# Performance work log

Measured on AMD Instinct MI355X. Metric: run time of the kernel, lower is better.

The kernel has to match this reference:

```python
import math
import jax
import jax.numpy as jnp
from jax import lax
import numpy as np

D_MODEL = 1024
BATCH = 16
SEQ = 2048
DEPTH = 2
DEC_BATCH = 2
DEC_SEQ = 16384

BRANCH_W = 512
N_BRANCH = 3
HY_W = BRANCH_W
HY_ORDER = 2
HY_SHORT = 3
HY_EMB = 33
HY_FILTER_HIDDEN = 64
HY_FAST_PCT = 0.3
HY_SLOW_PCT = 1.5
HY_TARGET = 1e-2
MLA_HEADS = 4
MLA_NOPE = 128
MLA_ROPE = 64
MLA_V = 128
MLA_Q_LORA = 256
MLA_KV_LORA = 128
ROPE_THETA = 10000.0
Q_BLOCK = 128
GDN_HEADS = 4
GDN_DK = 128
GDN_DV = 128
GDN_CONV = 3
GDN_CHUNK = 64
D_FF = -(-8 * D_MODEL // (3 * 256)) * 256
NORM_EPS = 1e-6

IN_SIZES = (
    (HY_ORDER + 1) * HY_W,
    MLA_Q_LORA,
    MLA_KV_LORA + MLA_ROPE,
    GDN_HEADS * (2 * GDN_DK + GDN_DV),
    GDN_HEADS * GDN_DV,
    2 * GDN_HEADS,
    2 * GDN_HEADS,
    N_BRANCH * D_MODEL,
)
D_IN = sum(IN_SIZES)


def rms_norm(x, g):
    xf = x.astype(jnp.float32)
    y = xf * lax.rsqrt(jnp.mean(xf * xf, axis=-1, keepdims=True) + NORM_EPS)
    return (y * g.astype(jnp.float32)).astype(x.dtype)


def centred_dwconv(x, w):
    k = w.shape[0]
    p = k // 2
    L = x.shape[1]
    xp = jnp.pad(x, ((0, 0), (p, p), (0, 0)))
    out = xp[:, 0:L] * w[0]
    for i in range(1, k):
        out = out + xp[:, i:i + L] * w[i]
    return out


def hyena_filter_bank(L, w1, b1, freq, w2, b2, w3):
    f32 = jnp.float32
    t = jnp.linspace(0.0, 1.0, L, dtype=f32)[:, None]
    bands = (HY_EMB - 1) // 2
    wpos = (2.0 * math.pi / L) * jnp.arange(L, dtype=f32)[:, None]
    fr = jnp.linspace(1e-4, bands - 1, bands, dtype=f32)[None, :]
    feats = jnp.concatenate([t, jnp.cos(fr * wpos), -jnp.sin(fr * wpos)], axis=-1)
    freq = freq.astype(f32)
    h = jnp.sin(freq * (feats @ w1.astype(f32) + b1.astype(f32)))
    h = jnp.sin(freq * (h @ w2.astype(f32) + b2.astype(f32)))
    h = (h @ w3.astype(f32)).reshape(L, HY_ORDER, 2, HY_W)
    deltas = jnp.abs(jnp.linspace(math.log(HY_TARGET) / HY_SLOW_PCT,
                                  math.log(HY_TARGET) / HY_FAST_PCT, HY_W, dtype=f32))
    h = h * jnp.exp(-t * deltas)[:, None, None, :]
    fwd = h[:, :, 0]
    bwd = h[1:, :, 1][::-1]
    kern = jnp.concatenate([fwd, jnp.zeros((1, HY_ORDER, HY_W), f32), bwd], axis=0)
    kern = kern / jnp.sum(jnp.abs(kern), axis=0, keepdims=True)
    return jnp.fft.rfft(kern, axis=0)


def hyena_mixer(u, conv_w, conv_b, w1, b1, freq, w2, b2, w3, skip):
    L = u.shape[1]
    u = (centred_dwconv(u, conv_w) + conv_b).astype(jnp.float32)
    x1, x2, v = jnp.split(u, 3, axis=-1)
    kf = hyena_filter_bank(L, w1, b1, freq, w2, b2, w3)
    z = v
    for o, gate in enumerate((x1, x2)):
        zf = jnp.fft.rfft(z, n=2 * L, axis=1)
        conv = jnp.fft.irfft(zf * kf[None, :, o], n=2 * L, axis=1)[:, :L]
        z = gate * (conv + skip[o].astype(jnp.float32) * z)
    return z


def rope_tables(L):
    half = MLA_ROPE // 2
    inv = ROPE_THETA ** (-jnp.arange(half, dtype=jnp.float32) / half)
    ang = jnp.arange(L, dtype=jnp.float32)[:, None] * inv[None, :]
    return jnp.cos(ang), jnp.sin(ang)


def apply_rope(x, cos, sin):
    x1, x2 = jnp.split(x, 2, axis=-1)
    return jnp.concatenate([x1 * cos - x2 * sin, x2 * cos + x1 * sin], axis=-1).astype(x.dtype)


def mla_mixer(q_lat, kv_lat, q_norm, wq_b, kv_norm, wkv_b):
    B, L, _ = q_lat.shape
    q = (rms_norm(q_lat, q_norm) @ wq_b).reshape(B, L, MLA_HEADS, MLA_NOPE + MLA_ROPE)
    q_nope, q_pe = q[..., :MLA_NOPE], q[..., MLA_NOPE:]
    c_kv, k_pe = kv_lat[..., :MLA_KV_LORA], kv_lat[..., MLA_KV_LORA:]
    kv = (rms_norm(c_kv, kv_norm) @ wkv_b).reshape(B, L, MLA_HEADS, MLA_NOPE + MLA_V)
    k_nope, v = kv[..., :MLA_NOPE], kv[..., MLA_NOPE:]
    cos, sin = rope_tables(L)
    q_pe = apply_rope(q_pe, cos[:, None, :], sin[:, None, :])
    k_pe = apply_rope(k_pe, cos, sin)
    scale = (MLA_NOPE + MLA_ROPE) ** -0.5
    nblk = L // Q_BLOCK
    qn_b = jnp.moveaxis(q_nope.reshape(B, nblk, Q_BLOCK, MLA_HEADS, MLA_NOPE), 1, 0)
    qp_b = jnp.moveaxis(q_pe.reshape(B, nblk, Q_BLOCK, MLA_HEADS, MLA_ROPE), 1, 0)

    def attend(args):
        qn, qp = args
        s = (jnp.einsum('bqhd,bkhd->bhqk', qn, k_nope)
             + jnp.einsum('bqhr,bkr->bhqk', qp, k_pe))
        p = jax.nn.softmax(s.astype(jnp.float32) * scale, axis=-1).astype(v.dtype)
        return jnp.einsum('bhqk,bkhd->bqhd', p, v)

    o = lax.map(attend, (qn_b, qp_b))
    return jnp.moveaxis(o, 0, 1).reshape(B, L, MLA_HEADS * MLA_V)


def l2_normalise(x):
    return x * lax.rsqrt(jnp.sum(x * x, axis=-1, keepdims=True) + NORM_EPS)


def chunk_gated_delta(q, k, v, g, beta):
    B, L, H, DK = q.shape
    DV = v.shape[-1]
    C = GDN_CHUNK
    N = L // C

    def chunks(t):
        return jnp.swapaxes(t.reshape(B, N, C, H, t.shape[-1]), 2, 3)

    q, k, v = chunks(q), chunks(k), chunks(v)
    g = jnp.swapaxes(g.reshape(B, N, C, H), 2, 3)
    beta = jnp.swapaxes(beta.reshape(B, N, C, H), 2, 3)
    gc = jnp.cumsum(g, axis=-1)
    idx = jnp.arange(C)
    causal = idx[:, None] >= idx[None, :]
    strict = idx[:, None] > idx[None, :]
    decay_mask = jnp.exp(jnp.where(causal, gc[..., :, None] - gc[..., None, :], -jnp.inf))
    kb = k * beta[..., None]
    vb = v * beta[..., None]
    a_strict = jnp.where(strict, jnp.einsum('bnhid,bnhjd->bnhij', kb, k) * decay_mask, 0.0)
    m = a_strict + jnp.eye(C, dtype=q.dtype)
    rhs = jnp.concatenate([vb, kb * jnp.exp(gc)[..., None]], axis=-1)
    sol = lax.linalg.triangular_solve(m, rhs, left_side=True, lower=True, unit_diagonal=True)
    u, w = sol[..., :DV], sol[..., DV:]
    attn_qk = jnp.einsum('bnhid,bnhjd->bnhij', q, k) * decay_mask
    q_dec = q * jnp.exp(gc)[..., None]
    k_dec = k * jnp.exp(gc[..., -1:] - gc)[..., None]
    chunk_decay = jnp.exp(gc[..., -1])

    def step(S, xs):
        w_c, u_c, qd, kd, aqk, dec = xs
        v_new = u_c - jnp.einsum('bhcd,bhde->bhce', w_c, S)
        o = jnp.einsum('bhcd,bhde->bhce', qd, S) + jnp.einsum('bhij,bhje->bhie', aqk, v_new)
        S = S * dec[..., None, None] + jnp.einsum('bhcd,bhce->bhde', kd, v_new)
        return S, o

    xs = tuple(jnp.moveaxis(t, 1, 0) for t in (w, u, q_dec, k_dec, attn_qk, chunk_decay))
    S0 = jnp.zeros((B, H, DK, DV), q.dtype)
    _, o = lax.scan(step, S0, xs)
    return jnp.transpose(o, (1, 0, 3, 2, 4)).reshape(B, L, H, DV)


def gdn_mixer(qkv, z, b_raw, a_raw, conv_w, a_log, dt_bias, out_norm):
    B, L, _ = qkv.shape
    f32 = jnp.float32
    qkv = jax.nn.silu(centred_dwconv(qkv, conv_w).astype(f32))
    nqk = GDN_HEADS * GDN_DK
    q = l2_normalise(qkv[..., :nqk].reshape(B, L, GDN_HEADS, GDN_DK)) * (GDN_DK ** -0.5)
    k = l2_normalise(qkv[..., nqk:2 * nqk].reshape(B, L, GDN_HEADS, GDN_DK))
    v = qkv[..., 2 * nqk:].reshape(B, L, GDN_HEADS, GDN_DV)
    beta = jax.nn.sigmoid(b_raw.astype(f32)).reshape(B, L, 2, GDN_HEADS)
    g = (-jnp.exp(a_log.astype(f32))
         * jax.nn.softplus(a_raw.astype(f32).reshape(B, L, 2, GDN_HEADS) + dt_bias.astype(f32)))
    o_f = chunk_gated_delta(q, k, v, g[:, :, 0], beta[:, :, 0])
    flip = lambda t: jnp.flip(t, axis=1)
    o_b = flip(chunk_gated_delta(flip(q), flip(k), flip(v), flip(g[:, :, 1]), flip(beta[:, :, 1])))
    o = rms_norm(o_f + o_b, out_norm) * jax.nn.silu(z.astype(f32).reshape(B, L, GDN_HEADS, GDN_DV))
    return o.reshape(B, L, GDN_HEADS * GDN_DV)


def trunk_layer(x, norm_mix_pre, norm_mix_post, norm_ffn_pre, norm_ffn_post, w_in,
                hy_conv_w, hy_conv_b, hy_ffn_w1, hy_ffn_b1, hy_sin_freq, hy_ffn_w2, hy_ffn_b2,
                hy_ffn_w3, hy_skip, mla_q_norm, mla_wq_b, mla_kv_norm, mla_wkv_b,
                gdn_conv_w, gdn_a_log, gdn_dt_bias, gdn_out_norm,
                w_branch, w_out, w_gate, w_up, w_down):
    B, L, _ = x.shape
    dt = x.dtype
    h = rms_norm(x, norm_mix_pre)
    proj = h @ w_in
    points = [int(p) for p in np.cumsum(IN_SIZES)[:-1]]
    hy_in, mla_q, mla_kv, gdn_qkv, gdn_z, gdn_b, gdn_a, gate_logits = jnp.split(proj, points, axis=-1)
    o_hy = hyena_mixer(hy_in, hy_conv_w, hy_conv_b, hy_ffn_w1, hy_ffn_b1, hy_sin_freq,
                       hy_ffn_w2, hy_ffn_b2, hy_ffn_w3, hy_skip)
    o_mla = mla_mixer(mla_q, mla_kv, mla_q_norm, mla_wq_b, mla_kv_norm, mla_wkv_b)
    o_gdn = gdn_mixer(gdn_qkv, gdn_z, gdn_b, gdn_a, gdn_conv_w, gdn_a_log, gdn_dt_bias, gdn_out_norm)
    gates = jax.nn.sigmoid(gate_logits.astype(jnp.float32)).astype(dt).reshape(B, L, N_BRANCH, D_MODEL)
    branches = (o_hy, o_mla, o_gdn)
    merged = gates[:, :, 0] * (branches[0].astype(dt) @ w_branch[0])
    for i in range(1, N_BRANCH):
        merged = merged + gates[:, :, i] * (branches[i].astype(dt) @ w_branch[i])
    x = x + rms_norm(merged @ w_out, norm_mix_post)
    h = rms_norm(x, norm_ffn_pre)
    f = (jax.nn.silu(h @ w_gate) * (h @ w_up)) @ w_down
    return x + rms_norm(f, norm_ffn_post)


def setup_inputs(seed: int = 0) -> dict:
    key = jax.random.key(seed)
    ks = iter(jax.random.split(key, 40))
    f32 = jnp.float32

    def nrm(shape, scale):
        return scale * jax.random.normal(next(ks), shape, f32)

    def gain(shape):
        return 1.0 + 0.05 * jax.random.normal(next(ks), shape, f32)

    D = D_MODEL
    x_prompt = nrm((BATCH, SEQ, D), 1.0)
    x_sample = nrm((DEC_BATCH, DEC_SEQ, D), 1.0)
    a_log = jnp.log(jax.random.uniform(next(ks), (DEPTH, 2, GDN_HEADS), f32, 1.0, 16.0))
    dt0 = jnp.exp(jax.random.uniform(next(ks), (DEPTH, 2, GDN_HEADS), f32,
                                     math.log(1e-3), math.log(1e-1)))
    dt_bias = dt0 + jnp.log(-jnp.expm1(-dt0))
    return {
        "x_prompt": x_prompt,
        "x_sample": x_sample,
        "norm_mix_pre": gain((DEPTH, D)),
        "norm_mix_post": gain((DEPTH, D)),
        "norm_ffn_pre": gain((DEPTH, D)),
        "norm_ffn_post": gain((DEPTH, D)),
# ... rest of the reference not shown
```

## Files before the change

### kernel.hip

```cpp
#include <hip/hip_runtime.h>
#include <hip/hip_cooperative_groups.h>
#include <cstdio>
#include <cmath>
namespace cg = cooperative_groups;

typedef unsigned short bf16;
using bf16x8 = __attribute__((ext_vector_type(8))) short;
using f32x4 = __attribute__((ext_vector_type(4))) float;
#define DI __device__ __forceinline__
#define NTHR 512
#define MFMA16(a, b, c) __builtin_amdgcn_mfma_f32_16x16x32_bf16((a), (b), (c), 0, 0, 0)

constexpr int DM = 1024;
constexpr int T = 32768;
constexpr int DFF = 2816;
constexpr int DIN = 7120;
constexpr float EPS = 1e-6f;

constexpr size_t E_WIN = 4224ull * 1024, E_WGT = 3072ull * 1024, E_WQ = 768ull * 256, E_WKV = 1024ull * 128,
                 E_WBR = 3ull * 1024 * 512, E_WOUT = 1024ull * 1024, E_WGU = 5632ull * 1024, E_WDN = 1024ull * 2816;
constexpr size_t EO_WIN = 0, EO_WGT = EO_WIN + E_WIN, EO_WQ = EO_WGT + E_WGT, EO_WKV = EO_WQ + E_WQ, EO_WBR = EO_WKV + E_WKV,
                 EO_WOUT = EO_WBR + E_WBR, EO_WGU = EO_WOUT + E_WOUT, EO_WDN = EO_WGU + E_WGU, E_WL = EO_WDN + E_WDN;
constexpr size_t OFF_W = 0;
constexpr size_t SZ_WL = E_WL * 2;
// ... 606 lines not shown
      const int cc = ht & 127;
#pragma unroll
      for (int i = 0; i < 64; ++i) {
        float v = bf2f(src[(size_t)(tokb + pos(i)) * 512 + h * 128 + cc]) * bs[i];
        if (ht >= 128) v *= __expf(gcs[i]);
        sol[i] = v;
      }
#pragma unroll
      for (int i = 1; i < 64; ++i) {
        float s0 = sol[i], s1 = 0.f, s2 = 0.f, s3 = 0.f;
#pragma unroll
        for (int m = 0; m < i; ++m) {
          const float t_ = Am[i * 68 + m] * sol[m];
          if ((m & 3) == 0) s0 -= t_; else if ((m & 3) == 1) s1 -= t_; else if ((m & 3) == 2) s2 -= t_; else s3 -= t_;
        }
        sol[i] = (s0 + s1) + (s2 + s3);
      }
      bf16* dst = ((ht < 128) ? CU : CW) + (size_t)item * 8192 + cc;
#pragma unroll
      for (int i = 0; i < 64; ++i) dst[i * 128] = f2bf(sol[i]);
    }
    if (ht < 64) GC[(size_t)item * 64 + ht] = gcs[ht];
    __syncthreads();
  }
}

DI void gdn_scan_item(const Ctx& c, int item) {
  const int tid = otid(), lane = tid & 63, w = tid >> 6;
  const int dvs = item & 3, dir = (item >> 2) & 1, h = (item >> 3) & 3, seq = item >> 5;
  const int L = c.L, NC = L / 64, tokb = seq * L;
  bf16* Wl = (bf16*)c.smem;
  bf16* Ql = Wl + 64 * 136;
  bf16* Ktl = Ql + 64 * 136;
  bf16* AQl = Ktl + 128 * 72;
  bf16* St = AQl + 64 * 72;
  bf16* VNt = St + 32 * 136;
  bf16* VNs = VNt + 32 * 72;
  float* gcs = (float*)(VNs + 32 * 72);
  const bf16* GQ = (const bf16*)(c.ws + OFF_GQ); const bf16* GK = (const bf16*)(c.ws + OFF_GK);
  const float* GC = (const float*)(c.ws + OFF_GC);
  const bf16* CW = (const bf16*)(c.ws + OFF_CW); const bf16* CU = (const bf16*)(c.ws + OFF_CU); const bf16* CAQK = (const bf16*)(c.ws + OFF_CAQK);
  bf16* O = (bf16*)(c.ws + (dir ? OFF_OB : OFF_OF));
  const int citem0 = ((seq * 4 + h) * 2 + dir) * NC;
  const int mi = w >> 1, nj = w & 1;
  const int fr = lane & 15, fq = (lane >> 4) * 8, q4 = (lane >> 4) * 4;
  uint4 rw0, rw1, rq0, rq1, rk0, rk1, ra; float rgc = 0.f; bf16 ru[4];
  const int srow = tid >> 3, sseg = (tid & 7) * 16;
  const int krow = lane, kseg = w * 16;
  const int arow = tid >> 3, aseg = (tid & 7) * 8;
  auto pos = [&](int n, int i) -> int { return dir ? (L - 1 - (n * 64 + i)) : (n * 64 + i); };
  auto prefetch = [&](int n) {
    const size_t ci = (size_t)(citem0 + n);
    const bf16* pw = CW + ci * 8192 + srow * 128 + sseg;
    rw0 = *(const uint4*)pw; rw1 = *(const uint4*)(pw + 8);
    const bf16* pq = GQ + (size_t)(tokb + pos(n, srow)) * 512 + h * 128 + sseg;
    rq0 = *(const uint4*)pq; rq1 = *(const uint4*)(pq + 8);
    const bf16* pk = GK + (size_t)(tokb + pos(n, krow)) * 512 + h * 128 + kseg;
    rk0 = *(const uint4*)pk; rk1 = *(const uint4*)(pk + 8);
    ra = *(const uint4*)(CAQK + ci * 4096 + arow * 64 + aseg);
    if (tid < 64) rgc = GC[ci * 64 + tid];
#pragma unroll
    for (int r = 0; r < 4; ++r) ru[r] = CU[ci * 8192 + (mi * 16 + q4 + r) * 128 + dvs * 32 + nj * 16 + fr];
  };
  auto stage = [&]() {
    *(uint4*)(Wl + srow * 136 + sseg) = rw0; *(uint4*)(Wl + srow * 136 + sseg + 8) = rw1;
    *(uint4*)(Ql + srow * 136 + sseg) = rq0; *(uint4*)(Ql + srow * 136 + sseg + 8) = rq1;
    const unsigned kv[8] = {rk0.x, rk0.y, rk0.z, rk0.w, rk1.x, rk1.y, rk1.z, rk1.w};
#pragma unroll
    for (int e = 0; e < 8; ++e) {
      Ktl[(kseg + 2 * e) * 72 + krow] = (bf16)(kv[e] & 0xffffu);
      Ktl[(kseg + 2 * e + 1) * 72 + krow] = (bf16)(kv[e] >> 16);
    }
    *(uint4*)(AQl + arow * 72 + aseg) = ra;
    if (tid < 64) gcs[tid] = rgc;
  };
  f32x4 S[2];
  S[0] = f32x4{0.f, 0.f, 0.f, 0.f}; S[1] = f32x4{0.f, 0.f, 0.f, 0.f};
  __syncthreads();
  for (int e = tid; e < 32 * 136; e += NTHR) St[e] = 0;
  prefetch(0);
  stage();
  __syncthreads();
  for (int n = 0; n < NC; ++n) {
    float ucur[4];
#pragma unroll
    for (int r = 0; r < 4; ++r) ucur[r] = bf2f(ru[r]);
    if (n + 1 < NC) prefetch(n + 1);
    const float gl = gcs[63];
    {
      f32x4 a1 = f32x4{0.f, 0.f, 0.f, 0.f};
#pragma unroll
      for (int k0 = 0; k0 < 128; k0 += 32) {
        const bf16x8 a = *(const bf16x8*)(Wl + (mi * 16 + fr) * 136 + k0 + fq);
        const bf16x8 b = *(const bf16x8*)(St + (nj * 16 + fr) * 136 + k0 + fq);
        a1 = MFMA16(a, b, a1);
      }
      float vn[4], vs[4];
#pragma unroll
      for (int r = 0; r < 4; ++r) { vn[r] = ucur[r] - a1[r]; vs[r] = vn[r] * __expf(gl - gcs[mi * 16 + q4 + r]); }
      uint2 p; p.x = pack2(vn[0], vn[1]); p.y = pack2(vn[2], vn[3]);
      *(uint2*)(VNt + (nj * 16 + fr) * 72 + mi * 16 + q4) = p;
      p.x = pack2(vs[0], vs[1]); p.y = pack2(vs[2], vs[3]);
      *(uint2*)(VNs + (nj * 16 + fr) * 72 + mi * 16 + q4) = p;
    }
    __syncthreads();
    {
      f32x4 a1 = f32x4{0.f, 0.f, 0.f, 0.f}, a2 = f32x4{0.f, 0.f, 0.f, 0.f};
#pragma unroll
      for (int k0 = 0; k0 < 128; k0 += 32) {
        const bf16x8 a = *(const bf16x8*)(Ql + (mi * 16 + fr) * 136 + k0 + fq);
        const bf16x8 b = *(const bf16x8*)(St + (nj * 16 + fr) * 136 + k0 + fq);
        a1 = MFMA16(a, b, a1);
      }
#pragma unroll
      for (int k0 = 0; k0 < 64; k0 += 32) {
        const bf16x8 a = *(const bf16x8*)(AQl + (mi * 16 + fr) * 72 + k0 + fq);
        const bf16x8 b = *(const bf16x8*)(VNt + (nj * 16 + fr) * 72 + k0 + fq);
        a2 = MFMA16(a, b, a2);
      }
#pragma unroll
      for (int r = 0; r < 4; ++r) {
        const int i = mi * 16 + q4 + r;
        const float o = __expf(gcs[i]) * a1[r] + a2[r];
        O[(size_t)(tokb + pos(n, i)) * 512 + h * 128 + dvs * 32 + nj * 16 + fr] = f2bf(o);
      }
    }
    {
      const float dec = __expf(gl);
#pragma unroll
      for (int jj = 0; jj < 2; ++jj) {
        f32x4 a3 = f32x4{0.f, 0.f, 0.f, 0.f};
#pragma unroll
        for (int k0 = 0; k0 < 64; k0 += 32) {
          const bf16x8 a = *(const bf16x8*)(Ktl + (w * 16 + fr) * 72 + k0 + fq);
          const bf16x8 b = *(const bf16x8*)(VNs + (jj * 16 + fr) * 72 + k0 + fq);
          a3 = MFMA16(a, b, a3);
        }
#pragma unroll
        for (int r = 0; r < 4; ++r) S[jj][r] = dec * S[jj][r] + a3[r];
      }
    }
    __syncthreads();
#pragma unroll
    for (int jj = 0; jj < 2; ++jj) {
      uint2 p; p.x = pack2(S[jj][0], S[jj][1]); p.y = pack2(S[jj][2], S[jj][3]);
      *(uint2*)(St + (jj * 16 + fr) * 136 + w * 16 + q4) = p;
    }
    if (n + 1 < NC) stage();
    __syncthreads();
  }
}

using u32x2 = __attribute__((ext_vector_type(2))) unsigned;
DI void attn_item(const Ctx& c, int item) {
  const int tid = otid(), lane = tid & 63, w = tid >> 6;
  const int L = c.L, nqt = L / 128;
  const int lq = c.logL - 7; const int qt = item & (nqt - 1), h = (item >> lq) & 3, seq = item >> (lq + 2);
  constexpr int KSZ = 64 * 200, VSZ = 128 * 72;
  bf16* Ks = (bf16*)c.smem;
  bf16* Vs = Ks + 2 * KSZ;
  const bf16* Q = (const bf16*)(c.ws + OFF_Q); const bf16* Kb = (const bf16*)(c.ws + OFF_K); const bf16* Vt = (const bf16*)(c.ws + OFF_VT);
  bf16* Og = (bf16*)(c.ws + OFF_OMLA);
  const int fr = lane & 15, fq = (lane >> 4) * 8, q4 = (lane >> 4) * 4;
  const int tq0 = seq * L + qt * 128 + w * 16;
  bf16x8 bq[6];
#pragma unroll
  for (int ks = 0; ks < 6; ++ks) bq[ks] = *(const bf16x8*)(Q + (size_t)(tq0 + fr) * 768 + h * 192 + ks * 32 + fq);
  float m_ = -1e30f, l_ = 0.f;
  f32x4 oacc[8];
#pragma unroll
  for (int d = 0; d < 8; ++d) oacc[d] = f32x4{0.f, 0.f, 0.f, 0.f};
  const float sc = 0.07216878364870322f * 1.4426950408889634f;
  const bf16* Kg = Kb + (size_t)seq * L * 768 + h * 192;
  const bf16* Vg = Vt + (size_t)(seq * 4 + h) * 128 * L;
  int krow[3], kseg[3];
#pragma unroll
  for (int r = 0; r < 3; ++r) { const int idx = tid + NTHR * r; krow[r] = idx / 24; kseg[r] = (idx % 24) * 8; }
  const int vrow0 = tid >> 3, vseg = (tid & 7) * 8;
  u32x4 rk[3], rv[2];
  const int ntile = L >> 6;
#define ATT_LOAD(KT)                                                                                    \
  { _Pragma("unroll") for (int r = 0; r < 3; ++r) rk[r] = *(const u32x4*)(Kg + (size_t)((KT) * 64 + krow[r]) * 768 + kseg[r]); \
    _Pragma("unroll") for (int r = 0; r < 2; ++r) rv[r] = *(const u32x4*)(Vg + (size_t)(vrow0 + 64 * r) * L + (KT) * 64 + vseg); }
#define ATT_STORE(BUF)                                                                                  \
  { _Pragma("unroll") for (int r = 0; r < 3; ++r) *(u32x4*)(Ks + (BUF) * KSZ + krow[r] * 200 + kseg[r]) = rk[r];              \
    _Pragma("unroll") for (int r = 0; r < 2; ++r) *(u32x4*)(Vs + (BUF) * VSZ + (vrow0 + 64 * r) * 72 + vseg) = rv[r]; }
  __syncthreads();
  ATT_LOAD(0)
  ATT_STORE(0)
  if (ntile > 1) ATT_LOAD(1)
  __syncthreads();
  for (int kt = 0; kt < ntile; ++kt) {
    const bf16* ks_ = Ks + (kt & 1) * KSZ; const bf16* vs_ = Vs + (kt & 1) * VSZ;
    f32x4 s[4];
#pragma unroll
    for (int j = 0; j < 4; ++j) s[j] = f32x4{0.f, 0.f, 0.f, 0.f};
#pragma unroll
    for (int ks = 0; ks < 6; ++ks)
#pragma unroll
      for (int j = 0; j < 4; ++j) {
        const bf16x8 a = *(const bf16x8*)(ks_ + (j * 16 + fr) * 200 + ks * 32 + fq);
        s[j] = MFMA16(a, bq[ks], s[j]);
      }
    float mx = s[0][0];
#pragma unroll
    for (int j = 0; j < 4; ++j)
#pragma unroll
      for (int r = 0; r < 4; ++r) mx = fmaxf(mx, s[j][r]);
    mx = fmaxf(mx, __shfl_xor(mx, 16)); mx = fmaxf(mx, __shfl_xor(mx, 32));
    const float mn = fmaxf(m_, mx * sc);
    const float alpha = __builtin_amdgcn_exp2f(m_ - mn);
    m_ = mn;
    float ps = 0.f;
#pragma unroll
    for (int j = 0; j < 4; ++j)
#pragma unroll
      for (int r = 0; r < 4; ++r) { s[j][r] = __builtin_amdgcn_exp2f(s[j][r] * sc - mn); ps += s[j][r]; }
    l_ = l_ * alpha + ps;
#pragma unroll
    for (int d = 0; d < 8; ++d)
#pragma unroll
      for (int r = 0; r < 4; ++r) oacc[d][r] *= alpha;
#pragma unroll
    for (int kk = 0; kk < 2; ++kk) {
      u32x4 pb;
      pb[0] = pack2(s[2 * kk][0], s[2 * kk][1]); pb[1] = pack2(s[2 * kk][2], s[2 * kk][3]);
      pb[2] = pack2(s[2 * kk + 1][0], s[2 * kk + 1][1]); pb[3] = pack2(s[2 * kk + 1][2], s[2 * kk + 1][3]);
      const bf16x8 pbv = __builtin_bit_cast(bf16x8, pb);
#pragma unroll
      for (int d = 0; d < 8; ++d) {
        const bf16* vrow = vs_ + (d * 16 + fr) * 72 + q4;
        const u32x2 lo = *(const u32x2*)(vrow + (2 * kk) * 16), hi = *(const u32x2*)(vrow + (2 * kk + 1) * 16);
        u32x4 av; av[0] = lo[0]; av[1] = lo[1]; av[2] = hi[0]; av[3] = hi[1];
        oacc[d] = MFMA16(__builtin_bit_cast(bf16x8, av), pbv, oacc[d]);
      }
    }
    if (kt + 1 < ntile) ATT_STORE((kt + 1) & 1)
    if (kt + 2 < ntile) ATT_LOAD(kt + 2)
    __syncthreads();
  }
#undef ATT_LOAD
#undef ATT_STORE
  float l = l_;
  l += __shfl_xor(l, 16); l += __shfl_xor(l, 32);
  const float inv = 1.f / l;
#pragma unroll
  for (int d = 0; d < 8; ++d) {
    u32x2 o; o[0] = pack2(oacc[d][0] * inv, oacc[d][1] * inv); o[1] = pack2(oacc[d][2] * inv, oacc[d][3] * inv);
    *(u32x2*)(Og + (size_t)(tq0 + fr) * 512 + h * 128 + d * 16 + q4) = o;
  }
}

typedef float v2f __attribute__((ext_vector_type(2)));
DI v2f vcmul(v2f a, v2f b) { return a.xx * b + a.yy * v2f{-b.y, b.x}; }
DI v2f vcmulc(v2f a, v2f b) { return a.xx * v2f{b.x, -b.y} + a.yy * v2f{b.y, b.x}; }
DI float2 cmul(float2 a, float2 b) { return make_float2(a.x * b.x - a.y * b.y, a.x * b.y + a.y * b.x); }
template <bool INV>
DI void fft_lds(float2* buf_, int L, int logL, int gtid, int NTG) {
  v2f* buf = (v2f*)buf_;
  if (!INV) {
    int s = L >> 1;
    if (logL & 1) {
      const float is2 = 0.5f / (float)s;
#pragma unroll 4
      for (int t = gtid; t < (L >> 1); t += NTG) {
        const int k = t & (s - 1), i = ((t - k) << 1) | k, j = i + s;
        const v2f a = buf[i], b = buf[j];
        const float fr = (float)k * is2;
        const v2f w = v2f{cos2pi(fr), sin2pi(fr)};
        buf[i] = a + b;
        buf[j] = vcmulc(a - b, w);
      }
      __syncthreads();
      s >>= 1;
    }
    for (; s >= 2; s >>= 2) {
      const int S = s >> 1;
      const float i4 = 0.25f / (float)S;
#pragma unroll 4
      for (int t = gtid; t < (L >> 2); t += NTG) {
        const int k = t & (S - 1), base = ((t - k) << 2) | k;
        const v2f a0 = buf[base], a1 = buf[base + S], a2 = buf[base + 2 * S], a3 = buf[base + 3 * S];
        const float fr = (float)k * i4;
        const v2f w1 = v2f{cos2pi(fr), sin2pi(fr)};
        const v2f w2 = vcmul(w1, w1);
        const v2f x0 = a0 + a2;
        const v2f x2 = vcmulc(a0 - a2, w1);
        const v2f x1 = a1 + a3;
        const v2f d13 = vcmulc(a1 - a3, w1);
        const v2f x3 = v2f{d13.y, -d13.x};
        buf[base] = x0 + x1;
        buf[base + S] = vcmulc(x0 - x1, w2);
        buf[base + 2 * S] = x2 + x3;
        buf[base + 3 * S] = vcmulc(x2 - x3, w2);
      }
      __syncthreads();
    }
  } else {
    int S = 1;
    const int nf = logL >> 1;
    for (int f = 0; f < nf; ++f, S <<= 2) {
      const float i4 = 0.25f / (float)S;
#pragma unroll 4
      for (int t = gtid; t < (L >> 2); t += NTG) {
        const int k = t & (S - 1), base = ((t - k) << 2) | k;
        const v2f p0 = buf[base], p1 = buf[base + S], p2 = buf[base + 2 * S], p3 = buf[base + 3 * S];
        const float fr = (float)k * i4;
        const v2f w1 = v2f{cos2pi(fr), sin2pi(fr)};
        const v2f w2 = vcmul(w1, w1);
        const v2f b1 = vcmul(p1, w2), b3 = vcmul(p3, w2);
        const v2f q0 = p0 + b1, q1 = p0 - b1, q2 = p2 + b3, q3 = p2 - b3;
        const v2f c2 = vcmul(q2, w1);
        const v2f t3 = vcmul(q3, w1); const v2f c3 = v2f{-t3.y, t3.x};
        buf[base] = q0 + c2;
        buf[base + 2 * S] = q0 - c2;
        buf[base + S] = q1 + c3;
        buf[base + 3 * S] = q1 - c3;
      }
      __syncthreads();
    }
    if (logL & 1) {
      const int s = L >> 1;
      const float is2 = 0.5f / (float)s;
#pragma unroll 4
      for (int t = gtid; t < (L >> 1); t += NTG) {
        const int k = t & (s - 1), i = ((t - k) << 1) | k, j = i + s;
        const v2f a = buf[i];
        const float fr = (float)k * is2;
        const v2f b = vcmul(buf[j], v2f{cos2pi(fr), sin2pi(fr)});
        buf[i] = a + b;
        buf[j] = a - b;
      }
      __syncthreads();
    }
  }
}

DI void hyena_item(const Ctx& c, int ch, float* red) {
  const int tid = otid(), lane = tid & 63, w = tid >> 6;
  const int L = c.L, logL = c.logL;
  const int G = (L == 2048) ? 4 : 1;
  const int NTG = NTHR / G, grp = tid / NTG, gtid = tid - grp * NTG;
  float2* buf0 = (float2*)c.smem;
  float2* bufg = buf0 + (size_t)grp * L;
  float* w3s = (float*)(c.smem + (size_t)G * L * 8);
  float2* HFB = (float2*)(c.ws + OFF_HYSCR + (size_t)blockIdx.x * SZ_HYSCR_BLK);
  float2* SPEC = HFB + 16384;
  float2* PART = HFB + 3 * 16384 + (size_t)grp * L;
  const bf16* H2t = (const bf16*)(c.ws + OFF_H2 + c.layer * SZ_H2L) + (c.group ? 64 * 2048 : 0);
  const float* w3 = c.in[14] + (size_t)c.layer * 64 * 2048;
  const float delta = fabsf(-3.0701134573253943f + (float)ch * ((-15.350567286626972f + 3.0701134573253943f) / 511.0f));
  const float tden = 1.0f / (float)(L - 1);
  const float i2L = 0.5f / (float)L;
  const int npairs = c.nseq >> 1;
  for (int o = 0; o < 2; ++o) {
    __syncthreads();
    if (tid < 128) w3s[tid] = w3[(size_t)(tid & 63) * 2048 + (2 * o + (tid >> 6)) * 512 + ch];
    __syncthreads();
    float asum = 0.f;
    for (int n2 = tid * 2; n2 < L; n2 += NTHR * 2) {
      float hf0 = 0.f, hb0 = 0.f, hf1 = 0.f, hb1 = 0.f;
#pragma unroll 16
      for (int j = 0; j < 64; ++j) {
        const unsigned hv = *(const unsigned*)(H2t + (size_t)j * L + n2);
        const float h0 = lo16(hv), h1 = hi16(hv), wf = w3s[j], wb = w3s[64 + j];
        hf0 += h0 * wf; hb0 += h0 * wb; hf1 += h1 * wf; hb1 += h1 * wb;
      }
      const float d0 = __expf(-((float)n2 * tden) * delta), d1 = __expf(-((float)(n2 + 1) * tden) * delta);
      hf0 *= d0; hb0 *= d0; hf1 *= d1; hb1 *= d1;
      buf0[n2] = make_float2(hf0, hb0); buf0[n2 + 1] = make_float2(hf1, hb1);
      asum += fabsf(hf0) + (n2 > 0 ? fabsf(hb0) : 0.f) + fabsf(hf1) + fabsf(hb1);
    }
#pragma unroll
    for (int m = 32; m >= 1; m >>= 1) asum += __shfl_xor(asum, m);
    if (lane == 0) red[w] = asum;
    __syncthreads();
    float tot = 0.f;
#pragma unroll
    for (int i = 0; i < 8; ++i) tot += red[i];
    const float inv = 1.f / tot;
    for (int n = tid; n < L; n += NTHR) { const float2 v = buf0[n]; HFB[n] = make_float2(v.x * inv, v.y * inv); }
    __syncthreads();
    for (int p = 0; p < 2; ++p) {
#pragma unroll 4
      for (int n = tid; n < L; n += NTHR) {
        const float hfn = HFB[n].x;
        const float hbm = (n > 0) ? HFB[L - n].y : 0.f;
        if (p == 0) buf0[n] = make_float2(hfn + hbm, 0.f);
        else {
          const float v = hfn - hbm; const float fr = (float)n * i2L;
          buf0[n] = make_float2(v * cos2pi(fr), -v * sin2pi(fr));
        }
      }
      __syncthreads();
      fft_lds<false>(buf0, L, logL, tid, NTHR);
      for (int n = tid; n < L; n += NTHR) SPEC[p * 16384 + n] = buf0[n];
      __syncthreads();
    }
    const float skip = c.in[15][(size_t)c.layer * 1024 + o * 512 + ch];
    const float scale = 0.5f / (float)L;
    const bf16* zin = (const bf16*)(c.ws + (o == 0 ? OFF_V : OFF_Z1));
    const bf16* gate = (const bf16*)(c.ws + (o == 0 ? OFF_X1 : OFF_X2));
    bf16* zo = (bf16*)(c.ws + (o == 0 ? OFF_Z1 : OFF_ZOUT));
// ... 154 lines not shown
  const int L = c.L;
  __syncthreads();
  for (int it = 0; it < 16; ++it) {
    const int t0 = m0 + (it & 1) * 64, c0 = (it >> 1) * 64, seq = t0 >> c.logL, n0 = t0 & (L - 1);
    {
      const int ch = tid >> 3, ts = (tid & 7) * 8;
      *(uint4*)(tile + ch * 72 + ts) = *(const uint4*)(ZO + ((size_t)(seq * 512 + c0 + ch)) * L + n0 + ts);
    }
    __syncthreads();
    {
      const int tr = tid >> 3, cs = (tid & 7) * 8;
      unsigned short v[8];
#pragma unroll
      for (int e = 0; e < 8; ++e) v[e] = tile[(cs + e) * 72 + tr];
      uint4 o; o.x = v[0] | ((unsigned)v[1] << 16); o.y = v[2] | ((unsigned)v[3] << 16); o.z = v[4] | ((unsigned)v[5] << 16); o.w = v[6] | ((unsigned)v[7] << 16);
      *(uint4*)(Oh + (size_t)(t0 + tr) * 512 + c0 + cs) = o;
    }
    __syncthreads();
  }
}

DI void phase_tail(const Ctx& c) {
  bf16* lds = (bf16*)c.smem;
  float* rstd = (float*)(c.smem + GEMM3_LDS); float* rowss = rstd + 128; float* rstd2 = rowss + 512;
  const bf16* W = (const bf16*)(c.ws + OFF_W + c.layer * SZ_WL);
  bf16* MERGED = (bf16*)(c.ws + OFF_MERGED);
  bf16* F = (bf16*)(c.ws + OFF_F);
  bf16* XB = (bf16*)(c.ws + OFF_XB);
  const int tid = otid(), lane = tid & 63, wave = tid >> 6, wm = wave >> 2, wn = wave & 3;
  for (int mt = blockIdx.x; mt < 256; mt += gridDim.x) {
    const int m0 = mt * 128;
    post_mix_rows(c, m0);
    compute_rstd2<float>(c.xin + (size_t)m0 * DM, DM, DM, rstd, 128);
    for (int nt = 0; nt < 8; ++nt) {
      const int wm2 = wave >> 1;
      f32x4 am[2][4]; acc2_zero<2, 4>(am);
#pragma unroll 1
      for (int b = 0; b < 3; ++b) {
        unsigned gp[2][4][2];
        {
          f32x4 ag[2][4]; acc2_zero<2, 4>(ag);
          gemm2<4, 2, 4, bf16>(ag, XB + (size_t)m0 * DM, DM, W + EO_WGT + ((size_t)b * 1024 + nt * 128) * DM, DM, DM, lds);
#pragma unroll
          for (int i = 0; i < 2; ++i)
#pragma unroll
            for (int j = 0; j < 4; ++j) {
              const int row0 = wm2 * 32 + i * 16 + (lane >> 4) * 4;
              gp[i][j][0] = pack2(sigmoidf_(ag[i][j][0] * rstd[row0]), sigmoidf_(ag[i][j][1] * rstd[row0 + 1]));
              gp[i][j][1] = pack2(sigmoidf_(ag[i][j][2] * rstd[row0 + 2]), sigmoidf_(ag[i][j][3] * rstd[row0 + 3]));
            }
        }
        f32x4 ab[2][4]; acc2_zero<2, 4>(ab);
        const bf16* Ob = (const bf16*)(c.ws + OFF_OHY + (size_t)b * SZ_T512) + (size_t)m0 * 512;
        gemm2<4, 2, 4, bf16>(ab, Ob, 512, W + EO_WBR + ((size_t)b * 1024 + nt * 128) * 512, 512, 512, lds);
#pragma unroll
        for (int i = 0; i < 2; ++i)
#pragma unroll
          for (int j = 0; j < 4; ++j) {
            am[i][j][0] += lo16(gp[i][j][0]) * ab[i][j][0]; am[i][j][1] += hi16(gp[i][j][0]) * ab[i][j][1];
            am[i][j][2] += lo16(gp[i][j][1]) * ab[i][j][2]; am[i][j][3] += hi16(gp[i][j][1]) * ab[i][j][3];
          }
      }
      __syncthreads();
      ACC2_FOREACH(4, 2, 4, ct_put<128>(lds, row, col, am[i][j][r]);)
      ct_flush<128, 128>(lds, MERGED + (size_t)m0 * 1024 + nt * 128, 1024);
    }
    __syncthreads();
    gemm_rownorm_residual(c, m0, MERGED + (size_t)m0 * 1024, 1024, 1024, W + EO_WOUT, c.in[3] + c.layer * DM,
                          c.xin, c.xout, MERGED, lds, rowss, rstd2);
    for (int nt = 0; nt < 22; ++nt) {
      f32x4 acc[4][4]; acc2_zero<4, 4>(acc);
      gemm2<2, 4, 4, bf16>(acc, MERGED + (size_t)m0 * 1024, 1024, W + EO_WGU + (size_t)nt * 256 * DM, DM, DM, lds);
      __syncthreads();
#pragma unroll
      for (int i = 0; i < 4; ++i)
#pragma unroll
        for (int r = 0; r < 4; ++r) {
          const int row = wm * 64 + i * 16 + (lane >> 4) * 4 + r;
          const float rs = rstd2[row];
#pragma unroll
          for (int pp = 0; pp < 2; ++pp) {
            const float g = acc[i][2 * pp][r] * rs, u = acc[i][2 * pp + 1][r] * rs;
            ct_put<128>(lds, row, (wn * 2 + pp) * 16 + (lane & 15), siluf_(g) * u);
          }
        }
      ct_flush<128, 128>(lds, F + (size_t)m0 * DFF + nt * 128, DFF);
    }
    __syncthreads();
    gemm_rownorm_residual(c, m0, F + (size_t)m0 * DFF, DFF, DFF, W + EO_WDN, c.in[5] + c.layer * DM,
                          c.xout, c.xout, XB, lds, rowss, rstd);
  }
}

DI void grid_barrier(unsigned* bar, unsigned nb, unsigned& target) {
  asm volatile("s_waitcnt vmcnt(0) lgkmcnt(0)" ::: "memory");
  __syncthreads();
  target += nb;
  if (otid() == 0) {
    __builtin_amdgcn_fence(__ATOMIC_RELEASE, "agent");
    asm volatile("s_waitcnt vmcnt(0)" ::: "memory");
    __hip_atomic_fetch_add(bar, 1u, __ATOMIC_RELAXED, __HIP_MEMORY_SCOPE_AGENT);
    while (__hip_atomic_load(bar, __ATOMIC_RELAXED, __HIP_MEMORY_SCOPE_AGENT) < target) __builtin_amdgcn_s_sleep(2);
    __builtin_amdgcn_fence(__ATOMIC_ACQUIRE, "agent");
    asm volatile("s_waitcnt vmcnt(0)" ::: "memory");
  }
  __syncthreads();
}
#define GRID_SYNC() grid_barrier(bar, gridDim.x, bar_target)
extern "C" __global__ void __launch_bounds__(NTHR) mega(Params p) {
  extern __shared__ __attribute__((aligned(16))) char smem[];
  __shared__ int s_item;
  __shared__ float s_red[16];
  cg::grid_group grid = cg::this_grid();
  Ctx c;
  c.in = p.in; c.out = p.out; c.ws = p.ws; c.smem = smem;
  c.layer = 0; c.group = 0; c.nseq = 16; c.L = 2048; c.logL = 11; c.xin = nullptr; c.xout = nullptr;
  int* ctr = (int*)(p.ws + OFF_SMALL);
  unsigned* bar = (unsigned*)(p.ws + OFF_SMALL + 1024);
  unsigned bar_target = 0;
  grid.sync();

#ifdef ZERO_WS
  {
    uint4* z = (uint4*)p.ws; const uint4 zz = make_uint4(0, 0, 0, 0);
    for (size_t i = (size_t)blockIdx.x * NTHR + otid(); i < WS_NEED / 16; i += (size_t)gridDim.x * NTHR) z[i] = zz;
    for (int i = otid(); i < (int)(DYN_LDS / 4); i += NTHR) ((float*)smem)[i] = 0.f;
    GRID_SYNC();
  }
#endif
  phase_weights(c);
  phase_filter_mlp(c);
  GRID_SYNC();

#pragma unroll 1
  for (int group = 0; group < 2; ++group) {
#pragma unroll 1
    for (int layer = 0; layer < 2; ++layer) {
      c.layer = layer; c.group = group;
      c.nseq = group ? 2 : 16; c.L = group ? 16384 : 2048; c.logL = group ? 14 : 11;
      c.xout = p.out + (size_t)group * T * DM;
      c.xin = (layer == 0) ? (group ? p.in[1] : p.in[0]) : c.xout;

      if (layer == 0) { phase_x2bf(c); GRID_SYNC(); }
      phase_inproj(c);
      GRID_SYNC();
      phase_hyconv(c);
      phase_mla_proj(c);
      phase_gdn_prep(c);
      GRID_SYNC();
      phase_rope(c);
      phase_gdn_c1(c);
      GRID_SYNC();
      {
        const int n_scan = c.nseq * 32, n_hy = 512, n_att = c.nseq * 4 * (c.L / 128);
        const int total = n_scan + n_hy + n_att;
        int* my = ctr + (group * 2 + layer);
        for (;;) {
          __syncthreads();
          if (otid() == 0) s_item = atomicAdd(my, 1);
          __syncthreads();
          const int it = s_item;
          if (it >= total) break;
          if (it < n_scan) gdn_scan_item(c, it);
          else {
            const int i2 = it - n_scan, g3 = i2 / 3, r3 = i2 - g3 * 3;
            if (r3 < 2) attn_item(c, g3 * 2 + r3); else hyena_item(c, g3, s_red);
          }
        }
      }
      GRID_SYNC();
      phase_tail(c);
      GRID_SYNC();
    }
  }
}

extern "C" void kernel_launch(void* const* d_in, const int* in_sizes, int n_in,
                              void* d_out, int out_size, void* d_ws, size_t ws_size,
                              hipStream_t stream) {
  static int grid_blocks = 0;
  if (!grid_blocks) {
    int dev = 0, cus = 0, per_cu = 0;
    (void)hipGetDevice(&dev);
    (void)hipDeviceGetAttribute(&cus, hipDeviceAttributeMultiprocessorCount, dev);
    (void)hipFuncSetAttribute((const void*)mega, hipFuncAttributeMaxDynamicSharedMemorySize, (int)DYN_LDS);
    (void)hipOccupancyMaxActiveBlocksPerMultiprocessor(&per_cu, mega, NTHR, DYN_LDS);
    if (per_cu < 1) per_cu = 1;
    grid_blocks = cus * per_cu;
    if (grid_blocks > 256) grid_blocks = 256;
  }
  if (ws_size < WS_NEED) fprintf(stderr, "workspace too small: %zu < %zu\n", ws_size, (size_t)WS_NEED);
  (void)hipMemsetAsync((char*)d_ws + OFF_SMALL, 0, 4096, stream);
  Params p{};
  for (int i = 0; i < 29; ++i) p.in[i] = (const float*)d_in[i];
  p.out = (float*)d_out; p.ws = (char*)d_ws;
  void* args[] = {&p};
  hipError_t e = hipLaunchCooperativeKernel((void*)mega, dim3(grid_blocks), dim3(NTHR), args, DYN_LDS, stream);
  if (e != hipSuccess) fprintf(stderr, "coop launch failed: %s (grid %d)\n", hipGetErrorString(e), grid_blocks);
}
```

Baseline: 21.13 ms.

## Switch MLA attention to 32x32 MFMA with 256-row query tiles

The attention work item now uses 32x32x16 bf16 MFMA instead of 16x16x32, and each wave owns 32 query rows, so one item covers 256 queries. This halves the number of attention items and the K/V tile reloads per query. The V tile is stored to LDS in a permuted layout so a single 16-byte read feeds the MFMA operand. The dynamic scheduler also now runs all Hyena items before the attention items instead of interleaving them 1:2. The costs are higher register pressure (12 Q fragments plus 4x16 accumulators per lane) and coarser load balancing.

```diff
diff --git a/kernel.hip b/kernel.hip
--- a/kernel.hip
+++ b/kernel.hip
@@ -782,24 +782,28 @@
 }
 
 using u32x2 = __attribute__((ext_vector_type(2))) unsigned;
+using f32x16 = __attribute__((ext_vector_type(16))) float;
+#define MFMA32(a, b, c) __builtin_amdgcn_mfma_f32_32x32x16_bf16((a), (b), (c), 0, 0, 0)
 DI void attn_item(const Ctx& c, int item) {
   const int tid = otid(), lane = tid & 63, w = tid >> 6;
-  const int L = c.L, nqt = L / 128;
-  const int lq = c.logL - 7; const int qt = item & (nqt - 1), h = (item >> lq) & 3, seq = item >> (lq + 2);
+  const int L = c.L, nqt = L >> 8;
+  const int lq = c.logL - 8; const int qt = item & (nqt - 1), h = (item >> lq) & 3, seq = item >> (lq + 2);
   constexpr int KSZ = 64 * 200, VSZ = 128 * 72;
   bf16* Ks = (bf16*)c.smem;
   bf16* Vs = Ks + 2 * KSZ;
   const bf16* Q = (const bf16*)(c.ws + OFF_Q); const bf16* Kb = (const bf16*)(c.ws + OFF_K); const bf16* Vt = (const bf16*)(c.ws + OFF_VT);
   bf16* Og = (bf16*)(c.ws + OFF_OMLA);
-  const int fr = lane & 15, fq = (lane >> 4) * 8, q4 = (lane >> 4) * 4;
-  const int tq0 = seq * L + qt * 128 + w * 16;
-  bf16x8 bq[6];
-#pragma unroll
-  for (int ks = 0; ks < 6; ++ks) bq[ks] = *(const bf16x8*)(Q + (size_t)(tq0 + fr) * 768 + h * 192 + ks * 32 + fq);
+  const int r32 = lane & 31, hh = lane >> 5;
+  const int tq0 = seq * L + qt * 256 + w * 32;
+  bf16x8 bq[12];
+#pragma unroll
+  for (int ks = 0; ks < 12; ++ks) bq[ks] = *(const bf16x8*)(Q + (size_t)(tq0 + r32) * 768 + h * 192 + ks * 16 + 8 * hh);
   float m_ = -1e30f, l_ = 0.f;
-  f32x4 oacc[8];
-#pragma unroll
-  for (int d = 0; d < 8; ++d) oacc[d] = f32x4{0.f, 0.f, 0.f, 0.f};
+  f32x16 oacc[4];
+#pragma unroll
+  for (int dt = 0; dt < 4; ++dt)
+#pragma unroll
+    for (int i = 0; i < 16; ++i) oacc[dt][i] = 0.f;
   const float sc = 0.07216878364870322f * 1.4426950408889634f;
   const bf16* Kg = Kb + (size_t)seq * L * 768 + h * 192;
   const bf16* Vg = Vt + (size_t)(seq * 4 + h) * 128 * L;
@@ -807,6 +811,7 @@
 #pragma unroll
   for (int r = 0; r < 3; ++r) { const int idx = tid + NTHR * r; krow[r] = idx / 24; kseg[r] = (idx % 24) * 8; }
   const int vrow0 = tid >> 3, vseg = (tid & 7) * 8;
+  const int vpos = (vseg & 48) + ((vseg >> 3) & 1) * 4;
   u32x4 rk[3], rv[2];
   const int ntile = L >> 6;
 #define ATT_LOAD(KT)                                                                                    \
@@ -814,7 +819,10 @@
     _Pragma("unroll") for (int r = 0; r < 2; ++r) rv[r] = *(const u32x4*)(Vg + (size_t)(vrow0 + 64 * r) * L + (KT) * 64 + vseg); }
 #define ATT_STORE(BUF)                                                                                  \
   { _Pragma("unroll") for (int r = 0; r < 3; ++r) *(u32x4*)(Ks + (BUF) * KSZ + krow[r] * 200 + kseg[r]) = rk[r];              \
-    _Pragma("unroll") for (int r = 0; r < 2; ++r) *(u32x4*)(Vs + (BUF) * VSZ + (vrow0 + 64 * r) * 72 + vseg) = rv[r]; }
+    _Pragma("unroll") for (int r = 0; r < 2; ++r) {                                                                             \
+      bf16* vd_ = Vs + (BUF) * VSZ + (vrow0 + 64 * r) * 72 + vpos;                                                              \
+      u32x2 lo_, hi_; lo_[0] = rv[r][0]; lo_[1] = rv[r][1]; hi_[0] = rv[r][2]; hi_[1] = rv[r][3];                               \
+      *(u32x2*)vd_ = lo_; *(u32x2*)(vd_ + 8) = hi_; } }
   __syncthreads();
   ATT_LOAD(0)
   ATT_STORE(0)
@@ -822,49 +830,51 @@
   __syncthreads();
   for (int kt = 0; kt < ntile; ++kt) {
     const bf16* ks_ = Ks + (kt & 1) * KSZ; const bf16* vs_ = Vs + (kt & 1) * VSZ;
-    f32x4 s[4];
-#pragma unroll
-    for (int j = 0; j < 4; ++j) s[j] = f32x4{0.f, 0.f, 0.f, 0.f};
-#pragma unroll
-    for (int ks = 0; ks < 6; ++ks)
-#pragma unroll
-      for (int j = 0; j < 4; ++j) {
-        const bf16x8 a = *(const bf16x8*)(ks_ + (j * 16 + fr) * 200 + ks * 32 + fq);
-        s[j] = MFMA16(a, bq[ks], s[j]);
+    f32x16 s[2];
+#pragma unroll
+    for (int kg = 0; kg < 2; ++kg)
+#pragma unroll
+      for (int i = 0; i < 16; ++i) s[kg][i] = 0.f;
+#pragma unroll
+    for (int ks = 0; ks < 12; ++ks)
+#pragma unroll
+      for (int kg = 0; kg < 2; ++kg) {
+        const bf16x8 a = *(const bf16x8*)(ks_ + (kg * 32 + r32) * 200 + ks * 16 + 8 * hh);
+        s[kg] = MFMA32(a, bq[ks], s[kg]);
       }
     float mx = s[0][0];
 #pragma unroll
-    for (int j = 0; j < 4; ++j)
-#pragma unroll
-      for (int r = 0; r < 4; ++r) mx = fmaxf(mx, s[j][r]);
-    mx = fmaxf(mx, __shfl_xor(mx, 16)); mx = fmaxf(mx, __shfl_xor(mx, 32));
+    for (int kg = 0; kg < 2; ++kg)
+#pragma unroll
+      for (int i = 0; i < 16; ++i) mx = fmaxf(mx, s[kg][i]);
+    mx = fmaxf(mx, __shfl_xor(mx, 32));
     const float mn = fmaxf(m_, mx * sc);
     const float alpha = __builtin_amdgcn_exp2f(m_ - mn);
     m_ = mn;
     float ps = 0.f;
 #pragma unroll
-    for (int j = 0; j < 4; ++j)
-#pragma unroll
-      for (int r = 0; r < 4; ++r) { s[j][r] = __builtin_amdgcn_exp2f(s[j][r] * sc - mn); ps += s[j][r]; }
+    for (int kg = 0; kg < 2; ++kg)
+#pragma unroll
+      for (int i = 0; i < 16; ++i) { s[kg][i] = __builtin_amdgcn_exp2f(s[kg][i] * sc - mn); ps += s[kg][i]; }
     l_ = l_ * alpha + ps;
 #pragma unroll
-    for (int d = 0; d < 8; ++d)
-#pragma unroll
-      for (int r = 0; r < 4; ++r) oacc[d][r] *= alpha;
-#pragma unroll
-    for (int kk = 0; kk < 2; ++kk) {
-      u32x4 pb;
-      pb[0] = pack2(s[2 * kk][0], s[2 * kk][1]); pb[1] = pack2(s[2 * kk][2], s[2 * kk][3]);
-      pb[2] = pack2(s[2 * kk + 1][0], s[2 * kk + 1][1]); pb[3] = pack2(s[2 * kk + 1][2], s[2 * kk + 1][3]);
-      const bf16x8 pbv = __builtin_bit_cast(bf16x8, pb);
-#pragma unroll
-      for (int d = 0; d < 8; ++d) {
-        const bf16* vrow = vs_ + (d * 16 + fr) * 72 + q4;
-        const u32x2 lo = *(const u32x2*)(vrow + (2 * kk) * 16), hi = *(const u32x2*)(vrow + (2 * kk + 1) * 16);
-        u32x4 av; av[0] = lo[0]; av[1] = lo[1]; av[2] = hi[0]; av[3] = hi[1];
-        oacc[d] = MFMA16(__builtin_bit_cast(bf16x8, av), pbv, oacc[d]);
-      }
-    }
+    for (int dt = 0; dt < 4; ++dt)
+#pragma unroll
+      for (int i = 0; i < 16; ++i) oacc[dt][i] *= alpha;
+#pragma unroll
+    for (int kg = 0; kg < 2; ++kg)
+#pragma unroll
+      for (int st = 0; st < 2; ++st) {
+        u32x4 pb;
+        pb[0] = pack2(s[kg][8 * st + 0], s[kg][8 * st + 1]); pb[1] = pack2(s[kg][8 * st + 2], s[kg][8 * st + 3]);
+        pb[2] = pack2(s[kg][8 * st + 4], s[kg][8 * st + 5]); pb[3] = pack2(s[kg][8 * st + 6], s[kg][8 * st + 7]);
+        const bf16x8 pbv = __builtin_bit_cast(bf16x8, pb);
+#pragma unroll
+        for (int dt = 0; dt < 4; ++dt) {
+          const bf16x8 av = *(const bf16x8*)(vs_ + (dt * 32 + r32) * 72 + kg * 32 + 16 * st + 8 * hh);
+          oacc[dt] = MFMA32(av, pbv, oacc[dt]);
+        }
+      }
     if (kt + 1 < ntile) ATT_STORE((kt + 1) & 1)
     if (kt + 2 < ntile) ATT_LOAD(kt + 2)
     __syncthreads();
@@ -872,13 +882,15 @@
 #undef ATT_LOAD
 #undef ATT_STORE
   float l = l_;
-  l += __shfl_xor(l, 16); l += __shfl_xor(l, 32);
+  l += __shfl_xor(l, 32);
   const float inv = 1.f / l;
 #pragma unroll
-  for (int d = 0; d < 8; ++d) {
-    u32x2 o; o[0] = pack2(oacc[d][0] * inv, oacc[d][1] * inv); o[1] = pack2(oacc[d][2] * inv, oacc[d][3] * inv);
-    *(u32x2*)(Og + (size_t)(tq0 + fr) * 512 + h * 128 + d * 16 + q4) = o;
-  }
+  for (int dt = 0; dt < 4; ++dt)
+#pragma unroll
+    for (int g = 0; g < 4; ++g) {
+      u32x2 o; o[0] = pack2(oacc[dt][4 * g] * inv, oacc[dt][4 * g + 1] * inv); o[1] = pack2(oacc[dt][4 * g + 2] * inv, oacc[dt][4 * g + 3] * inv);
+      *(u32x2*)(Og + (size_t)(tq0 + r32) * 512 + h * 128 + dt * 32 + 8 * g + 4 * hh) = o;
+    }
 }
 
 typedef float v2f __attribute__((ext_vector_type(2)));
@@ -1339,7 +1351,7 @@
       phase_gdn_c1(c);
       GRID_SYNC();
       {
-        const int n_scan = c.nseq * 32, n_hy = 512, n_att = c.nseq * 4 * (c.L / 128);
+        const int n_scan = c.nseq * 32, n_hy = 512, n_att = c.nseq * 4 * (c.L / 256);
         const int total = n_scan + n_hy + n_att;
         int* my = ctr + (group * 2 + layer);
         for (;;) {
@@ -1350,8 +1362,8 @@
           if (it >= total) break;
           if (it < n_scan) gdn_scan_item(c, it);
           else {
-            const int i2 = it - n_scan, g3 = i2 / 3, r3 = i2 - g3 * 3;
-            if (r3 < 2) attn_item(c, g3 * 2 + r3); else hyena_item(c, g3, s_red);
+            const int i2 = it - n_scan;
+            if (i2 < n_hy) hyena_item(c, i2, s_red); else attn_item(c, i2 - n_hy);
           }
         }
       }
```

Result: faster. 18.95 ms (-10.3%).
